# Optimization experiments

Measured on AMD Instinct MI355X. Metric: run time of the kernel, lower is better.

Reference implementation:

```python
import jax, jax.numpy as jnp
from jax import lax

D_MODEL = 1024
BATCH = 4
SEQ = 8192
DEPTH = 2

PLE_DIM = 256
NSA_HEADS = 8
NSA_HEAD_DIM = 64
NSA_GROUPS = 2
NSA_Q_PER_GROUP = NSA_HEADS // NSA_GROUPS
CMP_BLOCK = 32
CMP_STRIDE = 16
CMP_HIDDEN = 4 * NSA_HEAD_DIM
SLC_BLOCK = 64
N_SELECT = 16
WINDOW = 512
Q_BLOCK = 128
RET_HEADS = 4
RET_HEAD_DIM = 128
RET_CHUNK = 128
ROPE_BASE = 10000.0
D_FF = 4 * D_MODEL
EPS = 1e-6
MASK_VALUE = -1e30
FORCE_SCORE = 1e4

NSA_Q_W = NSA_HEADS * NSA_HEAD_DIM
NSA_KV_W = NSA_GROUPS * NSA_HEAD_DIM
NSA_GATE_W = 3 * NSA_HEADS
RET_W = RET_HEADS * RET_HEAD_DIM
IN_SPLITS = (NSA_Q_W, NSA_KV_W, NSA_KV_W, NSA_KV_W, NSA_KV_W, NSA_KV_W, NSA_KV_W, NSA_GATE_W,
             RET_W, RET_W, RET_W, RET_W, D_MODEL, D_MODEL)
D_IN = sum(IN_SPLITS)


def split_cols(z, sizes):
    out = []
    off = 0
    for s in sizes:
        out.append(z[..., off:off + s])
        off += s
    return out


def rmsnorm(x, g):
    xf = x.astype(jnp.float32)
    y = xf * lax.rsqrt(jnp.mean(xf * xf, axis=-1, keepdims=True) + EPS)
    return (y * g.astype(jnp.float32)).astype(x.dtype)


def rms_noaffine(x):
    xf = x.astype(jnp.float32)
    return xf * lax.rsqrt(jnp.mean(xf * xf, axis=-1, keepdims=True) + EPS)


def masked_softmax(s, mask):
    s = jnp.where(mask, s, MASK_VALUE)
    m = jnp.max(s, axis=-1, keepdims=True)
    e = jnp.exp(s - m) * mask
    return e / jnp.maximum(jnp.sum(e, axis=-1, keepdims=True), 1e-30)


def rope(x, pos):
    half = x.shape[-1] // 2
    inv = ROPE_BASE ** (-jnp.arange(half, dtype=jnp.float32) / half)
    ang = pos[:, None] * inv[None, :]
    cos = jnp.cos(ang)[:, None, :]
    sin = jnp.sin(ang)[:, None, :]
    x1 = x[..., :half].astype(jnp.float32)
    x2 = x[..., half:].astype(jnp.float32)
    return jnp.concatenate([x1 * cos - x2 * sin, x1 * sin + x2 * cos], axis=-1)


def nsa_mixer(q_in, kc_in, vc_in, ks_in, vs_in, kw_in, vw_in, gate_logits,
              qn_g, kn_g, pos_k, pos_v, w1_k, w2_k, w1_v, w2_v):
    B, S = q_in.shape[:2]
    G, Hg, dh = NSA_GROUPS, NSA_Q_PER_GROUP, NSA_HEAD_DIM
    dtype = q_in.dtype
    scale = dh ** -0.5
    q = rmsnorm(q_in.reshape(B, S, G, Hg, dh).transpose(0, 2, 3, 1, 4), qn_g)

    def kv_heads(z):
        return z.reshape(B, S, G, dh).transpose(0, 2, 1, 3)

    k_c, v_c = kv_heads(kc_in), kv_heads(vc_in)
    k_s, v_s = rmsnorm(kv_heads(ks_in), kn_g), kv_heads(vs_in)
    k_w, v_w = rmsnorm(kv_heads(kw_in), kn_g), kv_heads(vw_in)
    gates = jax.nn.sigmoid(gate_logits.astype(jnp.float32)).reshape(B, S, 3, G, Hg).transpose(0, 3, 4, 1, 2)

    nc = S // CMP_STRIDE
    starts = jnp.arange(nc) * CMP_STRIDE
    idx = jnp.minimum(starts[:, None] + jnp.arange(CMP_BLOCK)[None, :], S - 1)
    cmp_end = starts + CMP_BLOCK - 1

    def compress(z, pos, w1, w2):
        zb = (z[:, :, idx] + pos).reshape(B, G, nc, CMP_BLOCK * dh)
        return jax.nn.gelu(zb @ w1) @ w2

    k_cmp = rmsnorm(compress(k_c, pos_k, w1_k, w2_k), kn_g)
    v_cmp = compress(v_c, pos_v, w1_v, w2_v)

    ns = S // SLC_BLOCK
    n_sel = min(N_SELECT, ns)
    ratio = SLC_BLOCK // CMP_STRIDE
    k_blk = k_s.reshape(B, G, ns, SLC_BLOCK, dh)
    v_blk = v_s.reshape(B, G, ns, SLC_BLOCK, dh)
    b_ix = jnp.arange(B)[:, None, None, None]
    g_ix = jnp.arange(G)[None, :, None, None]

    pad = ((0, 0), (0, 0), (WINDOW, 0), (0, 0))
    k_w_pad = jnp.pad(k_w, pad)
    v_w_pad = jnp.pad(v_w, pad)

    def query_block(c):
        q0 = c * Q_BLOCK
        qc = lax.dynamic_slice_in_dim(q, q0, Q_BLOCK, axis=3)
        gc = lax.dynamic_slice_in_dim(gates, q0, Q_BLOCK, axis=3)
        t = q0 + jnp.arange(Q_BLOCK)

        s = jnp.einsum('bghqd,bgnd->bghqn', qc, k_cmp).astype(jnp.float32) * scale
        p_cmp = masked_softmax(s, cmp_end[None, :] <= t[:, None])
        o_cmp = jnp.einsum('bghqn,bgnd->bghqd', p_cmp.astype(dtype), v_cmp)

        imp = jnp.sum(p_cmp, axis=2).reshape(B, G, Q_BLOCK, ns, ratio)
        imp_blk = jnp.sum(imp, axis=-1) + jnp.pad(imp[..., :-1, -1], ((0, 0), (0, 0), (0, 0), (1, 0)))
        blk = jnp.arange(ns)[None, :]
        cur = (t // SLC_BLOCK)[:, None]
        forced = (blk == 0) | (blk == cur) | (blk == cur - 1)
        score = jnp.where(forced, FORCE_SCORE, imp_blk)
        score = jnp.where(blk > cur, MASK_VALUE, score)
        _, sel = lax.top_k(score, n_sel)
        ks = k_blk[b_ix, g_ix, sel]
        vs = v_blk[b_ix, g_ix, sel]
        kpos = sel[..., None] * SLC_BLOCK + jnp.arange(SLC_BLOCK)
        smask = (kpos <= t[:, None, None]).reshape(B, G, Q_BLOCK, n_sel * SLC_BLOCK)[:, :, None]
        s = jnp.einsum('bghqd,bgqnkd->bghqnk', qc, ks).astype(jnp.float32) * scale
        p_slc = masked_softmax(s.reshape(B, G, Hg, Q_BLOCK, n_sel * SLC_BLOCK), smask)
        o_slc = jnp.einsum('bghqnk,bgqnkd->bghqd',
                           p_slc.reshape(B, G, Hg, Q_BLOCK, n_sel, SLC_BLOCK).astype(dtype), vs)

        kw = lax.dynamic_slice_in_dim(k_w_pad, q0, Q_BLOCK + WINDOW, axis=2)
        vw = lax.dynamic_slice_in_dim(v_w_pad, q0, Q_BLOCK + WINDOW, axis=2)
        wpos = q0 - WINDOW + jnp.arange(Q_BLOCK + WINDOW)
        dist = t[:, None] - wpos[None, :]
        wmask = (dist >= 0) & (dist < WINDOW) & (wpos[None, :] >= 0)
        s = jnp.einsum('bghqd,bgkd->bghqk', qc, kw).astype(jnp.float32) * scale
        p_win = masked_softmax(s, wmask)
        o_win = jnp.einsum('bghqk,bgkd->bghqd', p_win.astype(dtype), vw)

        return gc[..., 0:1] * o_cmp + gc[..., 1:2] * o_slc + gc[..., 2:3] * o_win

    out = lax.map(query_block, jnp.arange(S // Q_BLOCK))
    return out.transpose(1, 0, 4, 2, 3, 5).reshape(B, S, NSA_Q_W).astype(dtype)


def retention(q_in, k_in, v_in, g_in):
    B, S = q_in.shape[:2]
    H, dk, C = RET_HEADS, RET_HEAD_DIM, RET_CHUNK
    dtype = q_in.dtype
    pos = jnp.arange(S, dtype=jnp.float32)
    q = rope(q_in.reshape(B, S, H, dk), pos)
    k = rope(k_in.reshape(B, S, H, dk), pos) * (dk ** -0.5)
    v = v_in.reshape(B, S, H, dk).astype(jnp.float32)
    nch = S // C

    def chunks(z):
        return z.reshape(B, nch, C, H, dk).transpose(0, 3, 1, 2, 4)

    qc, kc, vc = chunks(q), chunks(k), chunks(v)
    gamma = 1.0 - 2.0 ** (-5.0 - jnp.arange(H, dtype=jnp.float32))
    lg = jnp.log(gamma)
    n = jnp.arange(C, dtype=jnp.float32)
    diff = n[:, None] - n[None, :]
    decay = jnp.where(diff >= 0, jnp.exp(lg[:, None, None] * jnp.maximum(diff, 0.0)), 0.0)
    xi = jnp.exp(lg[:, None] * (n + 1.0))[None, :, None, :, None]
    zeta = jnp.exp(lg[:, None] * (C - 1.0 - n))[None, :, None, :, None]
    g_chunk = jnp.exp(lg * C)[None, :, None, None]

    inner = jnp.einsum('bhcnd,bhcmd->bhcnm', qc, kc) * decay[None, :, None]
    inner = jnp.einsum('bhcnm,bhcme->bhcne', inner, vc)
    kv = jnp.einsum('bhcmd,bhcme->cbhde', kc * zeta, vc)

    def step(R, kv_c):
        return g_chunk * R + kv_c, R

    _, R_prev = lax.scan(step, jnp.zeros((B, H, dk, dk), jnp.float32), kv)
    cross = jnp.einsum('bhcnd,cbhde->bhcne', qc * xi, R_prev)
    y = rms_noaffine(inner + cross)
    y = y.transpose(0, 2, 3, 1, 4).reshape(B, S, RET_W)
    return (jax.nn.silu(g_in.astype(jnp.float32)) * y).astype(dtype)


def setup_inputs(seed: int = 0) -> dict:
    key = jax.random.key(seed)
    ks = jax.random.split(key, 21)
    f32 = jnp.float32

    def nrm(k, shape, scale):
        return jax.random.normal(k, shape, f32) * scale

    def gain(k, shape):
        return 1.0 + 0.1 * jax.random.normal(k, shape, f32)

    dh = NSA_HEAD_DIM
    return {
        "x": nrm(ks[0], (BATCH, SEQ, D_MODEL), 1.0),
        "p": nrm(ks[1], (DEPTH, BATCH, SEQ, PLE_DIM), 1.0),
        "norm_mix": gain(ks[2], (DEPTH, D_MODEL)),
        "w_in": nrm(ks[3], (DEPTH, D_MODEL, D_IN), D_MODEL ** -0.5),
        "nsa_q_norm": gain(ks[4], (DEPTH, dh)),
        "nsa_k_norm": gain(ks[5], (DEPTH, dh)),
        "cmp_pos_k": nrm(ks[6], (DEPTH, CMP_BLOCK, dh), 0.1),
        "cmp_pos_v": nrm(ks[7], (DEPTH, CMP_BLOCK, dh), 0.1),
        "cmp_w1_k": nrm(ks[8], (DEPTH, CMP_BLOCK * dh, CMP_HIDDEN), (CMP_BLOCK * dh) ** -0.5),
        "cmp_w2_k": nrm(ks[9], (DEPTH, CMP_HIDDEN, dh), CMP_HIDDEN ** -0.5),
        "cmp_w1_v": nrm(ks[10], (DEPTH, CMP_BLOCK * dh, CMP_HIDDEN), (CMP_BLOCK * dh) ** -0.5),
        "cmp_w2_v": nrm(ks[11], (DEPTH, CMP_HIDDEN, dh), CMP_HIDDEN ** -0.5),
        "w_up_nsa": nrm(ks[12], (DEPTH, NSA_Q_W, D_MODEL), NSA_Q_W ** -0.5),
        "w_up_ret": nrm(ks[13], (DEPTH, RET_W, D_MODEL), RET_W ** -0.5),
        "w_out": nrm(ks[14], (DEPTH, D_MODEL, D_MODEL), D_MODEL ** -0.5),
        "norm_mlp": gain(ks[15], (DEPTH, D_MODEL)),
        "w_ff1": nrm(ks[16], (DEPTH, D_MODEL, D_FF), D_MODEL ** -0.5),
        "w_ff2": nrm(ks[17], (DEPTH, D_FF, D_MODEL), D_FF ** -0.5),
        "norm_ple": gain(ks[18], (DEPTH, D_MODEL)),
        "w_ple": nrm(ks[19], (DEPTH, PLE_DIM, D_MODEL), PLE_DIM ** -0.5),
        "w_ple_gate": nrm(ks[20], (DEPTH, D_MODEL, D_MODEL), D_MODEL ** -0.5),
    }


def reference(x, p, norm_mix, w_in, nsa_q_norm, nsa_k_norm, cmp_pos_k, cmp_pos_v,
              cmp_w1_k, cmp_w2_k, cmp_w1_v, cmp_w2_v, w_up_nsa, w_up_ret, w_out,
              norm_mlp, w_ff1, w_ff2, norm_ple, w_ple, w_ple_gate):
    for i in range(DEPTH):
        h = rmsnorm(x, norm_mix[i])
        z = h @ w_in[i]
        (q_a, kc, vc, ks_, vs_, kw, vw, g_nsa, rq, rk, rv, rg, merge_a, merge_b) = split_cols(z, IN_SPLITS)
        y_a = nsa_mixer(q_a, kc, vc, ks_, vs_, kw, vw, g_nsa, nsa_q_norm[i], nsa_k_norm[i],
                        cmp_pos_k[i], cmp_pos_v[i], cmp_w1_k[i], cmp_w2_k[i], cmp_w1_v[i], cmp_w2_v[i]) @ w_up_nsa[i]
        y_b = retention(rq, rk, rv, rg) @ w_up_ret[i]
        mix = jax.nn.sigmoid(merge_a) * y_a + jax.nn.sigmoid(merge_b) * y_b
        x = x + mix @ w_out[i]
        h = rmsnorm(x, norm_mlp[i])
        x = x + jnp.square(jax.nn.relu(h @ w_ff1[i])) @ w_ff2[i]
        gate = jax.nn.sigmoid(rmsnorm(x, norm_ple[i]) @ w_ple_gate[i])
        x = x + gate * (p[i] @ w_ple[i])
    return x
```

## Files before the change

kernel.hip:

```cpp
#include <hip/hip_runtime.h>
#include <hip/hip_cooperative_groups.h>
#include <cstdio>
#include <cstdint>
namespace cg = cooperative_groups;

typedef __attribute__((ext_vector_type(8))) short bf16x8;
typedef __attribute__((ext_vector_type(4))) float f32x4;
typedef unsigned short bf16_t;
typedef __attribute__((ext_vector_type(4))) unsigned u32x4;
#define DI __device__ __forceinline__

#define T_TOK 32768
#define SEQ 8192
#define DM 1024
#define ZS 5400
#define C_Q 0
#define C_KC 512
#define C_VC 640
#define C_KS 768
#define C_VS 896
#define C_KW 1024
#define C_VW 1152
#define C_GT 1280
#define C_RQ 1304
// ... 473 lines not shown
  bf16_t* kcmp = (bf16_t*)(p.ws + O_KCMP);
  bf16_t* vcmpT = (bf16_t*)(p.ws + O_VCMPT);
  const float* kn = p.nsa_k_norm + layer * 64;
  for (int item = gw; item < 8192; item += nw) {
    const int kv = item >> 12, row = item & 4095;
    const bf16_t* hrow = hid + ((size_t)kv * 4096 + row) * 256;
    const float* w2 = (kv ? p.cmp_w2_v : p.cmp_w2_k) + (size_t)layer * 256 * 64;
    float acc = 0.f;
    for (int k8 = 0; k8 < 32; ++k8) {
      uint4 hv = *(const uint4*)(hrow + k8 * 8);
      const float* wr = w2 + (size_t)(k8 * 8) * 64 + lane;
      acc += bflo(hv.x) * wr[0];
      acc += bfhi(hv.x) * wr[64];
      acc += bflo(hv.y) * wr[128];
      acc += bfhi(hv.y) * wr[192];
      acc += bflo(hv.z) * wr[256];
      acc += bfhi(hv.z) * wr[320];
      acc += bflo(hv.w) * wr[384];
      acc += bfhi(hv.w) * wr[448];
    }
    if (kv == 0) {
      float ss = wave_sum(acc * acc, lane);
      float rs = rsqrtf(ss * (1.f / 64.f) + 1e-6f);
      kcmp[(size_t)row * 64 + lane] = f2bf(acc * rs * kn[lane]);
    } else {
      const int bg = row >> 9, c = row & 511;
      vcmpT[((size_t)(bg * 64 + lane)) * 512 + c] = f2bf(acc);
    }
  }
  const int gtid = VBID * 256 + tid_;
  const int gthreads = NVB * 256;
  for (int idx = gtid; idx < 65536; idx += gthreads) {
    const int d4 = idx & 31, e = (idx >> 5) & 127, h = (idx >> 12) & 3, b = idx >> 14;
    const float lg2 = log2f(1.f - exp2f(-5.f - (float)h));
    const float gch = exp2f(lg2 * 128.f);
    float r0 = 0.f, r1 = 0.f, r2 = 0.f, r3 = 0.f;
    bf16_t* ptr = z + ((size_t)(b * SEQ + e)) * ZS + C_RV + h * 128 + d4 * 4;
    for (int c0 = 0; c0 < 64; c0 += 16) {
      typedef __attribute__((ext_vector_type(2))) unsigned u32x2;
      u32x2 v[16];
#pragma unroll
      for (int i = 0; i < 16; ++i) v[i] = *(const u32x2*)(ptr + (size_t)(c0 + i) * 128 * ZS);
#pragma unroll
      for (int i = 0; i < 16; ++i) {
        u32x2 o;
        o.x = pack2(r0, r1);
        o.y = pack2(r2, r3);
        *(u32x2*)(ptr + (size_t)(c0 + i) * 128 * ZS) = o;
        r0 = gch * r0 + bflo(v[i].x);
        r1 = gch * r1 + bfhi(v[i].x);
        r2 = gch * r2 + bflo(v[i].y);
        r3 = gch * r3 + bfhi(v[i].y);
      }
    }
  }
}


DI void tile64_gload(int tid, u32x4& r0, u32x4& r1, const bf16_t* base, size_t stride) {
  {
    int idx = tid;
    int row = idx >> 3, ch = idx & 7;
    r0 = *(const u32x4*)(base + (size_t)row * stride + ch * 8);
  }
  {
    int idx = tid + 256;
    int row = idx >> 3, ch = idx & 7;
    r1 = *(const u32x4*)(base + (size_t)row * stride + ch * 8);
  }
}
DI void tile64_sstore(int tid, bf16_t* dst, const u32x4& r0, const u32x4& r1) {
  {
    int idx = tid;
    int row = idx >> 3, ch = idx & 7;
    *(u32x4*)(dst + row * 64 + ((ch ^ ((row >> 1) & 7)) << 3)) = r0;
  }
  {
    int idx = tid + 256;
    int row = idx >> 3, ch = idx & 7;
    *(u32x4*)(dst + row * 64 + ((ch ^ ((row >> 1) & 7)) << 3)) = r1;
  }
}

struct AttnSt { f32x4 O[2][4]; float m[2]; float l[2]; };

template <int MODE, bool FX>
DI void attn_compute(const int lane, const bf16_t* Ks, const bf16_t* Vs, const bf16x8 (&qf)[2][2], AttnSt& st, const float (&invl)[2],
                     int lo, int hi, float (&impA)[4], float (&impE)[4], const float CL) {
  const int quad = lane >> 4, col = lane & 15;
  f32x4 S[4][2];
#pragma unroll
  for (int kt = 0; kt < 4; ++kt)
#pragma unroll
    for (int hh = 0; hh < 2; ++hh) S[kt][hh] = f32x4{0.f, 0.f, 0.f, 0.f};
#pragma unroll
  for (int ks = 0; ks < 2; ++ks) {
#pragma unroll
    for (int kt = 0; kt < 4; ++kt) {
      int row = kt * 16 + col;
      bf16x8 kf = *(const bf16x8*)(Ks + row * 64 + (((ks * 4 + quad) ^ ((row >> 1) & 7)) << 3));
#pragma unroll
      for (int hh = 0; hh < 2; ++hh) S[kt][hh] = mfma16(kf, qf[hh][ks], S[kt][hh]);
    }
  }
  bf16x8 pf[2][2];
  const bool full = (lo <= 0) && (hi >= 63);
  const bool none = (hi < 0) || (lo > 63) || (hi < lo);
  if (__all(full || none)) {
    constexpr float L2E = 1.4426950408889634f;
#pragma unroll
    for (int hh = 0; hh < 2; ++hh) {
      float mL;
      float il = 1.f;
      if (FX) {
        mL = full ? CL : 1e30f;
        if (MODE == 1) il = invl[hh];
      } else if (MODE != 1) {
        float mx = -1e30f;
#pragma unroll
        for (int kt = 0; kt < 4; ++kt)
#pragma unroll
          for (int j = 0; j < 4; ++j) mx = fmaxf(mx, S[kt][hh][j]);
        mx = full ? mx : -1e30f;
        mx = fmaxf(mx, shx(mx, 16, lane));
        mx = fmaxf(mx, shx(mx, 32, lane));
        const float m_new = fmaxf(st.m[hh], mx);
        const float alpha = __expf(st.m[hh] - m_new);
        st.m[hh] = m_new;
        st.l[hh] *= alpha;
        if (MODE == 2) {
#pragma unroll
          for (int dt = 0; dt < 4; ++dt) st.O[hh][dt] *= alpha;
        }
        mL = full ? m_new * L2E : 1e30f;
      } else {
        mL = full ? st.m[hh] * L2E : 1e30f;
        il = invl[hh];
      }
      float rs = 0.f;
#pragma unroll
      for (int kt = 0; kt < 4; ++kt) {
        float a = 0.f;
#pragma unroll
        for (int j = 0; j < 4; ++j) {
          float pv = __builtin_amdgcn_exp2f(fmaf(S[kt][hh][j], L2E, -mL));
          if (MODE == 1) pv *= il;
          S[kt][hh][j] = pv;
          a += pv;
        }
        rs += a;
        if (MODE == 1) {
          impA[kt] += a;
          impE[kt] += S[kt][hh][3];
        }
      }
      if (MODE != 1) st.l[hh] += rs;
      if (MODE != 0) {
#pragma unroll
        for (int c = 0; c < 2; ++c)
          pf[hh][c] = mk8(pack2(S[2 * c][hh][0], S[2 * c][hh][1]), pack2(S[2 * c][hh][2], S[2 * c][hh][3]),
                          pack2(S[2 * c + 1][hh][0], S[2 * c + 1][hh][1]), pack2(S[2 * c + 1][hh][2], S[2 * c + 1][hh][3]));
      }
    }
  } else {
#pragma unroll
  for (int hh = 0; hh < 2; ++hh) {
    if (FX) {
      constexpr float L2E = 1.4426950408889634f;
      const float il = (MODE == 1) ? invl[hh] : 1.f;
      float rs = 0.f;
#pragma unroll
      for (int kt = 0; kt < 4; ++kt) {
        float a = 0.f;
#pragma unroll
        for (int j = 0; j < 4; ++j) {
          const int kl = kt * 16 + quad * 4 + j;
          const bool v = (kl >= lo) && (kl <= hi);
          float pv = v ? __builtin_amdgcn_exp2f(fmaf(S[kt][hh][j], L2E, -CL)) : 0.f;
          if (MODE == 1) pv *= il;
          S[kt][hh][j] = pv;
          a += pv;
        }
        rs += a;
        if (MODE == 1) {
          impA[kt] += a;
          impE[kt] += S[kt][hh][3];
        }
      }
      if (MODE != 1) st.l[hh] += rs;
      if (MODE != 0) {
#pragma unroll
        for (int c = 0; c < 2; ++c)
          pf[hh][c] = mk8(pack2(S[2 * c][hh][0], S[2 * c][hh][1]), pack2(S[2 * c][hh][2], S[2 * c][hh][3]),
                          pack2(S[2 * c + 1][hh][0], S[2 * c + 1][hh][1]), pack2(S[2 * c + 1][hh][2], S[2 * c + 1][hh][3]));
      }
      continue;
    }
    float mx = -1e30f;
#pragma unroll
    for (int kt = 0; kt < 4; ++kt)
#pragma unroll
      for (int j = 0; j < 4; ++j) {
        int kl = kt * 16 + quad * 4 + j;
        bool v = (kl >= lo) && (kl <= hi);
        float sv = v ? S[kt][hh][j] : -1e30f;
        S[kt][hh][j] = sv;
        mx = fmaxf(mx, sv);
      }
    if (MODE != 1) {
      mx = fmaxf(mx, shx(mx, 16, lane));
      mx = fmaxf(mx, shx(mx, 32, lane));
      float m_new = fmaxf(st.m[hh], mx);
      float alpha = __expf(st.m[hh] - m_new);
      st.m[hh] = m_new;
      float rs = 0.f;
#pragma unroll
      for (int kt = 0; kt < 4; ++kt)
#pragma unroll
        for (int j = 0; j < 4; ++j) {
          float sv = S[kt][hh][j];
          float pv = (sv > -1e29f) ? __expf(sv - m_new) : 0.f;
          rs += pv;
          S[kt][hh][j] = pv;
        }
      st.l[hh] = st.l[hh] * alpha + rs;
      if (MODE == 2) {
#pragma unroll
        for (int dt = 0; dt < 4; ++dt) st.O[hh][dt] *= alpha;
      }
    } else {
      const float mh = st.m[hh], il = invl[hh];
#pragma unroll
      for (int kt = 0; kt < 4; ++kt) {
        float a = 0.f;
#pragma unroll
        for (int j = 0; j < 4; ++j) {
          float sv = S[kt][hh][j];
          float pv = (sv > -1e29f) ? __expf(sv - mh) * il : 0.f;
          S[kt][hh][j] = pv;
          a += pv;
        }
        impA[kt] += a;
        impE[kt] += S[kt][hh][3];
      }
    }
    if (MODE != 0) {
#pragma unroll
      for (int c = 0; c < 2; ++c)
        pf[hh][c] = mk8(pack2(S[2 * c][hh][0], S[2 * c][hh][1]), pack2(S[2 * c][hh][2], S[2 * c][hh][3]),
                        pack2(S[2 * c + 1][hh][0], S[2 * c + 1][hh][1]), pack2(S[2 * c + 1][hh][2], S[2 * c + 1][hh][3]));
    }
  }
  }
  if (MODE != 0) {
#pragma unroll
    for (int dt = 0; dt < 4; ++dt) {
      const int row = dt * 16 + col;
      const int sw = (row >> 1) & 7;
#pragma unroll
      for (int c = 0; c < 2; ++c) {
        uint2 a = *(const uint2*)(Vs + row * 64 + (((4 * c + (quad >> 1)) ^ sw) << 3) + (quad & 1) * 4);
        uint2 b = *(const uint2*)(Vs + row * 64 + (((4 * c + 2 + (quad >> 1)) ^ sw) << 3) + (quad & 1) * 4);
        bf16x8 vf = mk8(a.x, a.y, b.x, b.y);
#pragma unroll
        for (int hh = 0; hh < 2; ++hh) st.O[hh][dt] = mfma16(vf, pf[hh][c], st.O[hh][dt]);
      }
    }
  }
}

DI void st_reset(AttnSt& st) {
#pragma unroll
  for (int h = 0; h < 2; ++h) {
    st.m[h] = -1e30f;
    st.l[h] = 0.f;
#pragma unroll
    for (int dt = 0; dt < 4; ++dt) st.O[h][dt] = f32x4{0.f, 0.f, 0.f, 0.f};
  }
}

template <bool FIRST>
DI void nsa_flush(const int quad, bf16_t* optr, const AttnSt& st, const float (&sc)[2]) {
#pragma unroll
  for (int h = 0; h < 2; ++h)
#pragma unroll
    for (int dt = 0; dt < 4; ++dt) {
      uint2* q = (uint2*)(optr + h * 64 + dt * 16 + quad * 4);
      f32x4 o = st.O[h][dt] * sc[h];
      if (!FIRST) {
        uint2 pv = *q;
        o[0] += bflo(pv.x); o[1] += bfhi(pv.x); o[2] += bflo(pv.y); o[3] += bfhi(pv.y);
      }
      uint2 u;
      u.x = pack2(o[0], o[1]);
      u.y = pack2(o[2], o[3]);
      *q = u;
    }
}

template <bool FX>
DI void nsa_tile(const Params& p, int b, int g, int tile, bf16_t* lds, const float CL) {
  const int tid = TID(), lane = tid & 63, w = tid >> 6, quad = lane >> 4, col = lane & 15;
  const int cur = tile;
  const int tok = tile * 64 + w * 16 + col;
  bf16_t* z = (bf16_t*)(p.ws + O_Z);
  const bf16_t* kcmp = (const bf16_t*)(p.ws + O_KCMP) + (size_t)(b * 2 + g) * 512 * 64;
  const bf16_t* vcmpT = (const bf16_t*)(p.ws + O_VCMPT) + (size_t)(b * 2 + g) * 64 * 512;
  const bf16_t* vsT = (const bf16_t*)(p.ws + O_VST) + (size_t)(b * 2 + g) * 64 * TS;
  const bf16_t* vwT = (const bf16_t*)(p.ws + O_VWT) + (size_t)(b * 2 + g) * 64 * TS;
  const bf16_t* zb = z + (size_t)b * SEQ * ZS;
  const bf16_t* ztok = z + ((size_t)(b * SEQ + tok)) * ZS;
  bf16_t* otok = (bf16_t*)(p.ws + O_ONSA) + ((size_t)(b * SEQ + tok)) * 512 + g * 256;
  bf16_t* Ks = lds;
  bf16_t* Vs = lds + 4096;
  float* impl = (float*)(lds + 8192);

  AttnSt st;
  float invl[2] = {0.f, 0.f};
  float dA[4] = {0.f, 0.f, 0.f, 0.f}, dE[4] = {0.f, 0.f, 0.f, 0.f};
  u32x4 rk0, rk1, rv0, rv1;
  bf16x8 qf[2][2];

  const int ncs = (cur < 16) ? 1 : (cur >> 4) + 1;
  const int chi = (tok >= 31) ? ((tok - 31) >> 4) : -1;

  for (int hp = 0; hp < 2; ++hp) {
#pragma unroll
    for (int hh = 0; hh < 2; ++hh)
#pragma unroll
      for (int ks = 0; ks < 2; ++ks) qf[hh][ks] = *(const bf16x8*)(ztok + C_Q + g * 256 + (hp * 2 + hh) * 64 + ks * 32 + quad * 8);
    st_reset(st);
    tile64_gload(tid, rk0, rk1, kcmp, 64);
    for (int s = 0; s < ncs; ++s) {
      __syncthreads();
      tile64_sstore(tid, Ks, rk0, rk1);
      __syncthreads();
      if (s + 1 < ncs) tile64_gload(tid, rk0, rk1, kcmp + (size_t)(s + 1) * 4096, 64);
      attn_compute<0, FX>(lane, Ks, Vs, qf, st, invl, 0, chi - s * 64, dA, dE, CL);
    }
#pragma unroll
    for (int h = 0; h < 2; ++h) {
      float l = st.l[h];
      l += shx(l, 16, lane);
      l += shx(l, 32, lane);
      invl[h] = (l > 0.f) ? 1.f / l : 0.f;
    }
    {
      float carry = 0.f;
      tile64_gload(tid, rk0, rk1, kcmp, 64);
      tile64_gload(tid, rv0, rv1, vcmpT, 512);
      for (int s = 0; s < ncs; ++s) {
        float iA[4] = {0.f, 0.f, 0.f, 0.f}, iE[4] = {0.f, 0.f, 0.f, 0.f};
        __syncthreads();
        tile64_sstore(tid, Ks, rk0, rk1);
        tile64_sstore(tid, Vs, rv0, rv1);
        __syncthreads();
        if (s + 1 < ncs) {
          tile64_gload(tid, rk0, rk1, kcmp + (size_t)(s + 1) * 4096, 64);
// ... 9 lines not shown
          if (hp == 0) *slot = val; else *slot += val;
        }
      }
    }
    {
      float sc[2];
#pragma unroll
      for (int h = 0; h < 2; ++h) sc[h] = sigmoidf(bf2f(ztok[C_GT + 0 * 8 + g * 4 + hp * 2 + h]));
      nsa_flush<true>(quad, otok + hp * 128, st, sc);
    }
  }

  uint32_t sw0, sw1, sw2, sw3;
  {
    uint32_t key[32];
#pragma unroll
    for (int i = 0; i < 32; ++i) {
      int j = i * 4 + quad;
      float sc = (i < ncs * 4) ? impl[i * 256 + tid] : 0.f;
      if (j == 0 || j == cur || j == cur - 1) sc = 1e4f;
      uint32_t k = (__float_as_uint(sc) & ~127u) | (uint32_t)(127 - j);
      key[i] = (j > cur) ? 0u : k;
    }
    uint32_t prev = 0xFFFFFFFFu;
    for (int r = 0; r < 16; ++r) {
      uint32_t mx = 0u;
#pragma unroll
      for (int i = 0; i < 32; ++i) {
        uint32_t k = key[i];
        k = (k < prev) ? k : 0u;
        mx = (k > mx) ? k : mx;
      }
      uint32_t o = shxu(mx, 16, lane);
      mx = (o > mx) ? o : mx;
      o = shxu(mx, 32, lane);
      mx = (o > mx) ? o : mx;
      prev = mx;
    }
    sw0 = 0u; sw1 = 0u; sw2 = 0u; sw3 = 0u;
#pragma unroll
    for (int i = 0; i < 32; ++i) {
      bool sel = (key[i] != 0u) && (key[i] >= prev);
      uint32_t bit = sel ? (1u << ((i & 7) * 4 + quad)) : 0u;
      if ((i >> 3) == 0) sw0 |= bit;
      else if ((i >> 3) == 1) sw1 |= bit;
      else if ((i >> 3) == 2) sw2 |= bit;
      else sw3 |= bit;
    }
    sw0 |= shxu(sw0, 16, lane); sw0 |= shxu(sw0, 32, lane);
    sw1 |= shxu(sw1, 16, lane); sw1 |= shxu(sw1, 32, lane);
    sw2 |= shxu(sw2, 16, lane); sw2 |= shxu(sw2, 32, lane);
    sw3 |= shxu(sw3, 16, lane); sw3 |= shxu(sw3, 32, lane);
  }

  for (int hp = 0; hp < 2; ++hp) {
#pragma unroll
    for (int hh = 0; hh < 2; ++hh)
#pragma unroll
      for (int ks = 0; ks < 2; ++ks) qf[hh][ks] = *(const bf16x8*)(ztok + C_Q + g * 256 + (hp * 2 + hh) * 64 + ks * 32 + quad * 8);
    st_reset(st);
    {
      const bf16_t* kb = zb + C_KS + g * 64;
      tile64_gload(tid, rk0, rk1, kb, ZS);
      tile64_gload(tid, rv0, rv1, vsT, TS);
      for (int s = 0; s <= cur; ++s) {
        __syncthreads();
        tile64_sstore(tid, Ks, rk0, rk1);
        tile64_sstore(tid, Vs, rv0, rv1);
        __syncthreads();
        if (s < cur) {
          tile64_gload(tid, rk0, rk1, kb + (size_t)(s + 1) * 64 * ZS, ZS);
          tile64_gload(tid, rv0, rv1, vsT + (s + 1) * 64, TS);
        }
        uint32_t wsel = (s < 32) ? sw0 : (s < 64) ? sw1 : (s < 96) ? sw2 : sw3;
        bool sel = (wsel >> (s & 31)) & 1u;
        int hi = sel ? (tok - s * 64) : -1;
        if (__any(hi >= 0)) attn_compute<2, FX>(lane, Ks, Vs, qf, st, invl, 0, hi, dA, dE, CL);
      }
    }
    {
      float sc[2];
#pragma unroll
      for (int h = 0; h < 2; ++h) {
        float l = st.l[h];
        l += shx(l, 16, lane);
        l += shx(l, 32, lane);
        sc[h] = (l > 0.f) ? sigmoidf(bf2f(ztok[C_GT + 1 * 8 + g * 4 + hp * 2 + h])) / l : 0.f;
      }
      nsa_flush<false>(quad, otok + hp * 128, st, sc);
    }
    st_reset(st);
    {
      const bf16_t* kb = zb + C_KW + g * 64;
      const int s0 = (cur >= 8) ? cur - 8 : 0;
      tile64_gload(tid, rk0, rk1, kb + (size_t)s0 * 64 * ZS, ZS);
      tile64_gload(tid, rv0, rv1, vwT + s0 * 64, TS);
      for (int s = s0; s <= cur; ++s) {
        __syncthreads();
        tile64_sstore(tid, Ks, rk0, rk1);
        tile64_sstore(tid, Vs, rv0, rv1);
        __syncthreads();
        if (s < cur) {
          tile64_gload(tid, rk0, rk1, kb + (size_t)(s + 1) * 64 * ZS, ZS);
          tile64_gload(tid, rv0, rv1, vwT + (s + 1) * 64, TS);
        }
        attn_compute<2, FX>(lane, Ks, Vs, qf, st, invl, tok - 511 - s * 64, tok - s * 64, dA, dE, CL);
      }
    }
    {
      float sc[2];
#pragma unroll
      for (int h = 0; h < 2; ++h) {
        float l = st.l[h];
        l += shx(l, 16, lane);
        l += shx(l, 32, lane);
        sc[h] = (l > 0.f) ? sigmoidf(bf2f(ztok[C_GT + 2 * 8 + g * 4 + hp * 2 + h])) / l : 0.f;
      }
      nsa_flush<false>(quad, otok + hp * 128, st, sc);
    }
  }
}

DI void load128(int tid, bf16_t* lds, const bf16_t* base, size_t stride) {
  u32x4 r[8];
#pragma unroll
  for (int i = 0; i < 8; ++i) {
    int idx = tid + 256 * i;
    int row = idx >> 4, ch = idx & 15;
    r[i] = *(const u32x4*)(base + (size_t)row * stride + ch * 8);
  }
#pragma unroll
  for (int i = 0; i < 8; ++i) {
    int idx = tid + 256 * i;
    int row = idx >> 4, ch = idx & 15;
    *(u32x4*)(lds + row * 128 + ((ch ^ (row & 15)) << 3)) = r[i];
  }
}

DI void ret_tile(const Params& p, int b, int h, int c, bf16_t* lds) {
  const int tid = TID(), lane = tid & 63, w = tid >> 6, quad = lane >> 4, col = lane & 15;
  const float lg2 = log2f(1.f - exp2f(-5.f - (float)h));
  bf16_t* z = (bf16_t*)(p.ws + O_Z);
  const bf16_t* rvT = (const bf16_t*)(p.ws + O_RVT);
  bf16_t* zc = z + ((size_t)(b * SEQ + c * 128)) * ZS;
  bf16x8 qf[2][4];
#pragma unroll
  for (int nt = 0; nt < 2; ++nt)
#pragma unroll
    for (int ks = 0; ks < 4; ++ks) {
      int n = 32 * w + nt * 16 + col;
      qf[nt][ks] = *(const bf16x8*)(zc + (size_t)n * ZS + C_RQ + h * 128 + ks * 32 + quad * 8);
    }
  f32x4 acc[8][2];
#pragma unroll
  for (int et = 0; et < 8; ++et)
#pragma unroll
    for (int nt = 0; nt < 2; ++nt) acc[et][nt] = f32x4{0.f, 0.f, 0.f, 0.f};
  __syncthreads();
  load128(tid, lds, zc + C_RV + h * 128, ZS);
  __syncthreads();
#pragma unroll
  for (int ks = 0; ks < 4; ++ks)
#pragma unroll
    for (int et = 0; et < 8; ++et) {
      int row = et * 16 + col;
      bf16x8 af = *(const bf16x8*)(lds + row * 128 + (((ks * 4 + quad) ^ (row & 15)) << 3));
#pragma unroll
      for (int nt = 0; nt < 2; ++nt) acc[et][nt] = mfma16(af, qf[nt][ks], acc[et][nt]);
    }
#pragma unroll
  for (int nt = 0; nt < 2; ++nt) {
    int n = 32 * w + nt * 16 + col;
    float xi = exp2f(lg2 * (float)(n + 1));
#pragma unroll
    for (int et = 0; et < 8; ++et) acc[et][nt] *= xi;
  }
  __syncthreads();
  load128(tid, lds, zc + C_RK + h * 128, ZS);
  __syncthreads();
  bf16x8 pf[2][4];
#pragma unroll
  for (int nt = 0; nt < 2; ++nt) {
    f32x4 s[8];
#pragma unroll
    for (int mt = 0; mt < 8; ++mt) s[mt] = f32x4{0.f, 0.f, 0.f, 0.f};
#pragma unroll
    for (int ks = 0; ks < 4; ++ks)
#pragma unroll
      for (int mt = 0; mt < 8; ++mt) {
        if (mt <= 2 * w + 1) {
          int row = mt * 16 + col;
          bf16x8 af = *(const bf16x8*)(lds + row * 128 + (((ks * 4 + quad) ^ (row & 15)) << 3));
          s[mt] = mfma16(af, qf[nt][ks], s[mt]);
        }
      }
    const int n = 32 * w + nt * 16 + col;
#pragma unroll
    for (int c2 = 0; c2 < 4; ++c2) {
// ... 103 lines not shown
  __syncthreads();
  g8_load(ra, rb, a, lda, b, ldb, 0, lrow, lch);
  g8_store(L, ra, rb, lrow, lch);
  __syncthreads();
  for (int kb = 0; kb < nkb; ++kb) {
    const int s = kb & 1;
    const int k1 = (kb + 1 < nkb) ? kb + 1 : kb;
    g8_load(ra, rb, a, lda, b, ldb, k1, lrow, lch);
    __builtin_amdgcn_sched_barrier(0);
    g8_compute(acc, L + s * 32768, wm, wn, lane);
    g8_store(L + (s ^ 1) * 32768, ra, rb, lrow, lch);
    __syncthreads();
  }
}
DI void zero_acc8(f32x4 (&acc)[8][4]) {
#pragma unroll
  for (int i = 0; i < 8; ++i)
#pragma unroll
    for (int j = 0; j < 4; ++j) acc[i][j] = f32x4{0.f, 0.f, 0.f, 0.f};
}
template <class F>
DI void gemm8_epi_staged(f32x4 (&acc)[8][4], int m0, int n0, bf16_t* L, F f, bf16_t* dst, size_t ld, int nmax) {
  const int tid = TID8(), lane = tid & 63, w = tid >> 6;
  const int wm = w >> 2, wn = w & 3;
#pragma unroll
  for (int half = 0; half < 2; ++half) {
    if (wm == half) {
#pragma unroll
      for (int i = 0; i < 8; ++i)
#pragma unroll
        for (int j = 0; j < 4; ++j) {
          const int ml = i * 16 + (lane & 15);
          const int nl = wn * 64 + j * 16 + (lane >> 4) * 4;
          f32x4 a = acc[i][j];
          f(m0 + half * 128 + ml, n0 + nl, a);
          uint2 u;
          u.x = pack2(a[0], a[1]);
          u.y = pack2(a[2], a[3]);
          *(uint2*)(L + ml * 264 + nl) = u;
        }
    }
    __syncthreads();
#pragma unroll
    for (int it = 0; it < 8; ++it) {
      const int idx = tid + 512 * it;
      const int row = idx >> 5, ch = idx & 31;
      const u32x4 v = *(const u32x4*)(L + row * 264 + ch * 8);
      const int n = n0 + ch * 8;
      if (n < nmax) *(u32x4*)(dst + (size_t)(m0 + half * 128 + row) * ld + n) = v;
    }
    __syncthreads();
  }
}
DI void gemm8_epi_resid(f32x4 (&acc)[8][4], int m0, int n0, int ntile8, bf16_t* L, const float* xin, float* out, bf16_t* xb, float* rowpart) {
  const int tid = TID8(), lane = tid & 63, w = tid >> 6;
  const int wm = w >> 2, wn = w & 3;
  float* red = (float*)L;
#pragma unroll
  for (int i = 0; i < 8; ++i) {
    const int ml = wm * 128 + i * 16 + (lane & 15);
    const size_t rowoff = (size_t)(m0 + ml) * DM;
    float ss = 0.f;
#pragma unroll
    for (int j = 0; j < 4; ++j) {
      const int n = n0 + wn * 64 + j * 16 + (lane >> 4) * 4;
      const float4 xv = *(const float4*)(xin + rowoff + n);
      const float o0 = xv.x + acc[i][j][0], o1 = xv.y + acc[i][j][1], o2 = xv.z + acc[i][j][2], o3 = xv.w + acc[i][j][3];
      *(float4*)(out + rowoff + n) = make_float4(o0, o1, o2, o3);
      ss += o0 * o0 + o1 * o1 + o2 * o2 + o3 * o3;
      uint2 u;
      u.x = pack2(o0, o1);
      u.y = pack2(o2, o3);
      *(uint2*)(xb + rowoff + n) = u;
    }
    ss += shx(ss, 16, lane);
    ss += shx(ss, 32, lane);
    if ((lane >> 4) == 0) red[wn * 256 + ml] = ss;
  }
  __syncthreads();
  {
    const int row = tid & 255, h = tid >> 8;
    rowpart[(size_t)(ntile8 * 2 + h) * T_TOK + m0 + row] = red[(2 * h) * 256 + row] + red[(2 * h + 1) * 256 + row];
  }
}
DI void row_rs8(float (&rsv)[8], const float* rowpart, int m0) {
  const int tid = TID8(), lane = tid & 63, wm = tid >> 8;
#pragma unroll
  for (int i = 0; i < 8; ++i) {
    const int m = m0 + wm * 128 + i * 16 + (lane & 15);
    float s = 0.f;
#pragma unroll
    for (int t = 0; t < 8; ++t) s += rowpart[(size_t)t * T_TOK + m];
    rsv[i] = rsqrtf(s * (1.f / 1024.f) + 1e-6f);
  }
}
DI void scale_rows8(f32x4 (&acc)[8][4], const float (&rsv)[8]) {
#pragma unroll
  for (int i = 0; i < 8; ++i)
#pragma unroll
    for (int j = 0; j < 4; ++j) acc[i][j] *= rsv[i];
}
#define GEMM8_TILE_LOOP(NT8)                                                            \
  for (int q_ = (int)(blockIdx.x >> 3), per_ = (int)(gridDim.x >> 3), xcd_ = (int)(blockIdx.x & 7), mt = 0, ntile = 0; \
       q_ < 16 * (NT8) && ((mt = (((xcd_ + 8 * (q_ / (4 * (NT8)))) << 2) + ((q_ % (4 * (NT8))) & 3)), ntile = ((q_ % (4 * (NT8))) >> 2)), true); \
       q_ += per_)

#define XB_TMO      128
#define XB_XCNT(j)  (256  + 64 * (j))
#define XB_XSUB(j)  (1280 + 64 * (j))
#define XB_XGEN(j)  (2304 + 64 * (j))
#define XB_TOP      3328
#define XB_TOPGEN   3392
#define XB_SPIN_CAP (1u << 20)
DI unsigned xb_ld(unsigned* p) { return __hip_atomic_load(p, __ATOMIC_RELAXED, __HIP_MEMORY_SCOPE_AGENT); }
DI unsigned xb_add(unsigned* p, unsigned v) { return __hip_atomic_fetch_add(p, v, __ATOMIC_RELAXED, __HIP_MEMORY_SCOPE_AGENT); }
DI unsigned xb_xcc_id() { return (unsigned)__builtin_amdgcn_s_getreg((3 << 11) | 20) & 0xFu; }
#define XB_SPIN(cond, bar) do { unsigned _sp = 0; while (cond) { __builtin_amdgcn_s_sleep(1); \
    if ((++_sp & 255u) == 0u) { if (xb_ld(&(bar)[XB_TMO])) break; if (_sp > XB_SPIN_CAP) { atomicAdd(&(bar)[XB_TMO], 1u); break; } } } } while (0)

DI void xcd_barrier(unsigned* bar, const unsigned x, const unsigned nloc, const unsigned nx) {
  asm volatile("s_waitcnt vmcnt(0)" ::: "memory");
  __syncthreads();
  if (threadIdx.x == 0) {
    __builtin_amdgcn_s_waitcnt(0);
    const unsigned old = xb_add(&bar[XB_XSUB(x)], 1u);
    const unsigned gen = old / nloc;
    if (old + 1u == (gen + 1u) * nloc) {
      __builtin_amdgcn_fence(__ATOMIC_RELEASE, "agent");
      asm volatile("s_waitcnt vmcnt(0)" ::: "memory");
      const unsigned og = xb_add(&bar[XB_TOP], 1u);
      const unsigned tg = og / nx;
      if (og + 1u == (tg + 1u) * nx) xb_add(&bar[XB_TOPGEN], 1u);
      else XB_SPIN(xb_ld(&bar[XB_TOPGEN]) == tg, bar);
      __builtin_amdgcn_fence(__ATOMIC_ACQUIRE, "agent");
      xb_add(&bar[XB_XGEN(x)], 1u);
      asm volatile("s_waitcnt vmcnt(0)" ::: "memory");
    } else {
      XB_SPIN(xb_ld(&bar[XB_XGEN(x)]) == gen, bar);
      __builtin_amdgcn_fence(__ATOMIC_ACQUIRE, "agent");
      asm volatile("s_waitcnt vmcnt(0)" ::: "memory");
    }
  }
  __syncthreads();
}

__global__ void __launch_bounds__(512, 2) mega(Params p) {
  extern __shared__ __attribute__((aligned(16))) bf16_t lds_all[];
  bf16_t* lds = lds_all + HALF() * 32768;
  cg::grid_group grid = cg::this_grid();
  const int nb = NVB;
  bf16_t* wt = (bf16_t*)(p.ws + O_WT);
  bf16_t* z = (bf16_t*)(p.ws + O_Z);
  bf16_t* hbuf = (bf16_t*)(p.ws + O_VST);
  bf16_t* ubuf = z;
  bf16_t* p16 = (bf16_t*)(p.ws + O_KVD);
  float* rowpart = (float*)(p.ws + O_RP);
  bf16_t* hid = (bf16_t*)(p.ws + O_HID);
  const float* bias = (const float*)(p.ws + O_BIAS);

  unsigned* bar = (unsigned*)(p.ws + O_BAR);
  const unsigned xb_x = xb_xcc_id();
  if (threadIdx.x == 0) (void)xb_add(&bar[XB_XCNT(xb_x)], 1u);
  unsigned xb_nloc = 1u, xb_nx = 1u;

  for (int layer = 0; layer < 2; ++layer) {
    const bf16_t* wl = wt;
// ... 28 lines not shown
    post_z(p, layer);
    xcd_barrier(bar, xb_x, xb_nloc, xb_nx);

    for (int u_ = (int)blockIdx.x, t = 0; (u_ < 64 || u_ - 64 < 512) && ((t = (u_ < 64) ? 2 * u_ + HALF() : 128 + 2 * (u_ - 64) + HALF()), true); u_ = (u_ < 64) ? 1 << 20 : u_ + (int)gridDim.x - 64) {
      f32x4 acc[4][4];
      zero_acc(acc);
      if (t < 128) {
        const int kv = t >> 6, mt = (t >> 1) & 31, ntile = t & 1;
        const int m0 = mt * 128, n0 = ntile * 128;
        const bf16_t* kvd = (const bf16_t*)(p.ws + O_KVD) + (size_t)kv * 8 * SEQ * 64;
        auto ap = [&](int r, int kb) -> const bf16_t* {
          int row = m0 + r;
          int bg = row >> 9, c = row & 511;
          int tk = 16 * c + kb;
          tk = tk > (SEQ - 1) ? (SEQ - 1) : tk;
          return kvd + ((size_t)(bg * SEQ + tk)) * 64;
        };
        gemm_accum(acc, ap, RowPtr{wl + (kv ? W_C1V : W_C1K) + (size_t)n0 * 2048, 2048}, 32, lds);
        const float* bs = bias + kv * 256;
        bf16_t* hd = hid + (size_t)kv * 4096 * 256;
        gemm_epi(acc, m0, n0, [&](int m, int n, f32x4& a) {
          float o[4];
#pragma unroll
          for (int j = 0; j < 4; ++j) {
            float xv = a[j] + bs[n + j];
            float y = 0.7978845608028654f * (xv + 0.044715f * xv * xv * xv);
            float th = 1.f - 2.f / (__expf(2.f * y) + 1.f);
            o[j] = 0.5f * xv * (1.f + th);
          }
          uint2 u;
          u.x = pack2(o[0], o[1]);
          u.y = pack2(o[2], o[3]);
          *(uint2*)(hd + (size_t)m * 256 + n) = u;
        });
      } else {
        const int idx = t - 128;
        const int c = idx & 63, bh = idx >> 6;
        const bf16_t* rvT = (const bf16_t*)(p.ws + O_RVT) + ((size_t)bh * 128) * TS + c * 128;
        const bf16_t* kzT = (const bf16_t*)(p.ws + O_KZT) + ((size_t)bh * 128) * TS + c * 128;
        gemm_accum(acc, RowPtr{rvT, TS}, RowPtr{kzT, TS}, 2, lds);
        bf16_t* dst = z + ((size_t)((bh >> 2) * SEQ + c * 128)) * ZS + C_RV + (bh & 3) * 128;
        gemm_epi_staged(acc, 0, 0, lds, [&](int, int, f32x4&) {}, dst, ZS, 128);
      }
    }
    xcd_barrier(bar, xb_x, xb_nloc, xb_nx);

    phase4b(p, layer);
    {
      const float* pl = p.p + (size_t)layer * T_TOK * 256;
      const int gtid = VBID * 256 + TID();
      const int gthreads = nb * 256;
      for (int i = gtid; i < T_TOK * 32; i += gthreads) {
        float4 a = ((const float4*)pl)[2 * i], b2 = ((const float4*)pl)[2 * i + 1];
        ((uint4*)p16)[i] = make_uint4(pack2(a.x, a.y), pack2(a.z, a.w), pack2(b2.x, b2.y), pack2(b2.z, b2.w));
      }
    }
    xcd_barrier(bar, xb_x, xb_nloc, xb_nx);

    float nsa_c;
    {
      const int ln = TID() & 63;
      float gq = fabsf(p.nsa_q_norm[layer * 64 + ln]), gk = fabsf(p.nsa_k_norm[layer * 64 + ln]);
#pragma unroll
      for (int o = 32; o > 0; o >>= 1) {
        gq = fmaxf(gq, shx(gq, o, ln));
        gk = fmaxf(gk, shx(gk, o, ln));
      }
      nsa_c = 8.f * gq * gk;
    }
    const bool nsa_fx = nsa_c < 30.f;
    const float nsa_cl = nsa_c * 1.4426950408889634f;
    for (int t = VBID; t < 2048; t += nb) {
      if (t < 1024) {
        const int tile = (t < 512) ? 127 - (t >> 3) : ((t - 512) >> 3), bg = t & 7;
        if (nsa_fx) nsa_tile<true>(p, bg >> 1, bg & 1, tile, lds, nsa_cl);
        else nsa_tile<false>(p, bg >> 1, bg & 1, tile, lds, 0.f);
      } else {
        const int idx = t - 1024;
        ret_tile(p, idx >> 8, (idx >> 6) & 3, idx & 63, lds);
      }
    }
    xcd_barrier(bar, xb_x, xb_nloc, xb_nx);

    GEMM_TILE_LOOP(8) {
      const int m0 = mt * 128, n0 = ntile * 128;
      f32x4 acc[4][4];
      zero_acc(acc);
      gemm_accum(acc, RowPtr{(const bf16_t*)(p.ws + O_ONSA) + (size_t)m0 * 512, 512}, RowPtr{wl + W_UPA + (size_t)n0 * 512, 512}, 8, lds);
      gemm_epi(acc, m0, n0, [&](int m, int n, f32x4& a) {
        uint2 ua = *(const uint2*)(z + (size_t)m * ZS + C_MA + n);
        uint2 ub = *(const uint2*)(z + (size_t)m * ZS + C_MB + n);
        a[0] *= sigmoidf(bflo(ua.x)) / sigmoidf(bflo(ub.x));
        a[1] *= sigmoidf(bfhi(ua.x)) / sigmoidf(bfhi(ub.x));
        a[2] *= sigmoidf(bflo(ua.y)) / sigmoidf(bflo(ub.y));
        a[3] *= sigmoidf(bfhi(ua.y)) / sigmoidf(bfhi(ub.y));
      });
      gemm_accum(acc, RowPtr{z + (size_t)m0 * ZS + C_RQ, ZS}, RowPtr{wl + W_UPR + (size_t)n0 * 512, 512}, 8, lds);
      gemm_epi_staged(acc, m0, n0, lds, [&](int m, int n, f32x4& a) {
        uint2 ub = *(const uint2*)(z + (size_t)m * ZS + C_MB + n);
        a[0] *= sigmoidf(bflo(ub.x)); a[1] *= sigmoidf(bfhi(ub.x));
        a[2] *= sigmoidf(bflo(ub.y)); a[3] *= sigmoidf(bfhi(ub.y));
      }, z + C_RK, ZS, 1024);
    }
    xcd_barrier(bar, xb_x, xb_nloc, xb_nx);

    GEMM8_TILE_LOOP(4) {
      const int m0 = mt * 256, n0 = ntile * 256;
      f32x4 acc8[8][4];
      zero_acc8(acc8);
      gemm8_accum(acc8, z + (size_t)m0 * ZS + C_RK, ZS, wl + W_OUT + (size_t)n0 * 1024, 1024, 16, lds_all);
      gemm8_epi_resid(acc8, m0, n0, ntile, lds_all, xin, p.out, hbuf, rowpart);
    }
    xcd_barrier(bar, xb_x, xb_nloc, xb_nx);

    GEMM8_TILE_LOOP(16) {
      const int m0 = mt * 256, n0 = ntile * 256;
      f32x4 acc8[8][4];
      zero_acc8(acc8);
      float rsv[8];
      row_rs8(rsv, rowpart, m0);
      gemm8_accum(acc8, hbuf + (size_t)m0 * DM, DM, wl + W_FF1 + (size_t)n0 * 1024, 1024, 16, lds_all);
      scale_rows8(acc8, rsv);
      gemm8_epi_staged(acc8, m0, n0, lds_all, [&](int, int, f32x4& a) {
        float r0 = fmaxf(a[0], 0.f), r1 = fmaxf(a[1], 0.f), r2 = fmaxf(a[2], 0.f), r3 = fmaxf(a[3], 0.f);
        a[0] = r0 * r0; a[1] = r1 * r1; a[2] = r2 * r2; a[3] = r3 * r3;
      }, ubuf, 4096, 4096);
    }
    xcd_barrier(bar, xb_x, xb_nloc, xb_nx);

    GEMM8_TILE_LOOP(4) {
      const int m0 = mt * 256, n0 = ntile * 256;
      f32x4 acc8[8][4];
      zero_acc8(acc8);
      gemm8_accum(acc8, ubuf + (size_t)m0 * 4096, 4096, wl + W_FF2 + (size_t)n0 * 4096, 4096, 64, lds_all);
      gemm8_epi_resid(acc8, m0, n0, ntile, lds_all, p.out, p.out, hbuf, rowpart);
    }
    xcd_barrier(bar, xb_x, xb_nloc, xb_nx);

    GEMM_TILE_LOOP(8) {
      const int m0 = mt * 128, n0 = ntile * 128;
      f32x4 acc[4][4];
      zero_acc(acc);
      gemm_accum(acc, RowPtr{p16 + (size_t)m0 * 256, 256}, RowPtr{wl + W_PLE + (size_t)n0 * 256, 256}, 4, lds);
      bf16_t* ppb = z + (size_t)T_TOK * 256;
      gemm_epi_staged(acc, m0, n0, lds, [&](int, int, f32x4&) {}, ppb, DM, 1024);
      zero_acc(acc);
      float rsv[4];
      row_rs(rsv, rowpart, m0);
      gemm_accum(acc, RowPtr{hbuf + (size_t)m0 * DM, DM}, RowPtr{wl + W_PG + (size_t)n0 * 1024, 1024}, 16, lds);
      scale_rows(acc, rsv);
      gemm_epi(acc, m0, n0, [&](int m, int n, f32x4& a) {
        uint2 pv = *(const uint2*)(ppb + (size_t)m * DM + n);
        float4* o = (float4*)(p.out + (size_t)m * DM + n);
        float4 xv = *o;
        *o = make_float4(xv.x + sigmoidf(a[0]) * bflo(pv.x), xv.y + sigmoidf(a[1]) * bfhi(pv.x),
                         xv.z + sigmoidf(a[2]) * bflo(pv.y), xv.w + sigmoidf(a[3]) * bfhi(pv.y));
      });
    }
    xcd_barrier(bar, xb_x, xb_nloc, xb_nx);
  }
}

extern "C" void kernel_launch(void* const* d_in, const int* in_sizes, int n_in,
                              void* d_out, int out_size, void* d_ws, size_t ws_size,
                              hipStream_t stream) {
  static int grid_blocks = 0;
  if (!grid_blocks) {
    int dev = 0, cus = 0, per_cu = 0;
    hipGetDevice(&dev);
    hipDeviceGetAttribute(&cus, hipDeviceAttributeMultiprocessorCount, dev);
    hipFuncSetAttribute((const void*)mega, hipFuncAttributeMaxDynamicSharedMemorySize, DYN_LDS);
    hipOccupancyMaxActiveBlocksPerMultiprocessor(&per_cu, mega, 512, DYN_LDS);
    if (per_cu > 1) per_cu = 1;
    if (per_cu < 1) per_cu = 1;
    grid_blocks = cus * per_cu;
  }
  if (ws_size < WS_NEED) {
    fprintf(stderr, "workspace too small: %zu < %llu\n", ws_size, (unsigned long long)WS_NEED);
    return;
  }
  Params p{};
  p.x = (const float*)d_in[0]; p.p = (const float*)d_in[1]; p.norm_mix = (const float*)d_in[2]; p.w_in = (const float*)d_in[3];
  p.nsa_q_norm = (const float*)d_in[4]; p.nsa_k_norm = (const float*)d_in[5]; p.cmp_pos_k = (const float*)d_in[6];
  p.cmp_pos_v = (const float*)d_in[7]; p.cmp_w1_k = (const float*)d_in[8]; p.cmp_w2_k = (const float*)d_in[9];
  p.cmp_w1_v = (const float*)d_in[10]; p.cmp_w2_v = (const float*)d_in[11]; p.w_up_nsa = (const float*)d_in[12];
  p.w_up_ret = (const float*)d_in[13]; p.w_out = (const float*)d_in[14]; p.norm_mlp = (const float*)d_in[15];
  p.w_ff1 = (const float*)d_in[16]; p.w_ff2 = (const float*)d_in[17]; p.norm_ple = (const float*)d_in[18];
  p.w_ple = (const float*)d_in[19]; p.w_ple_gate = (const float*)d_in[20];
  p.out = (float*)d_out; p.ws = (char*)d_ws;
  hipMemsetAsync((char*)d_ws + O_BAR, 0, BAR_BYTES, stream);
  void* args[] = {&p};
  hipError_t e = hipLaunchCooperativeKernel((void*)mega, dim3(grid_blocks), dim3(512), args, DYN_LDS, stream);
  if (e != hipSuccess) fprintf(stderr, "cooperative launch failed: %s (grid %d)\n", hipGetErrorString(e), grid_blocks);
}
```

Baseline: 5.633 ms.

## Use 256x256 GEMM tiles for up-proj and PLE, MFMA row-sum in NSA

Moves the merge up-projection GEMM and the PLE/gate GEMM from 128x128 tiles onto the larger 256x256 gemm8 tile path, adding a plain gemm8_epi helper for the epilogues. This raises operand reuse and cuts the number of tile iterations. Separately, in the selected and sliding-window branches of the fixed-max attention path, the softmax denominator is now computed with an MFMA against a ones vector instead of scalar sums plus cross-lane shuffles. That trades a few shuffles for extra MFMA work and more accumulator registers, which may lower occupancy.

```diff
diff --git a/kernel.hip b/kernel.hip
--- a/kernel.hip
+++ b/kernel.hip
@@ -579,7 +579,7 @@
   }
 }
 
-struct AttnSt { f32x4 O[2][4]; float m[2]; float l[2]; };
+struct AttnSt { f32x4 O[2][4]; f32x4 L[2]; float m[2]; float l[2]; };
 
 template <int MODE, bool FX>
 DI void attn_compute(const int lane, const bf16_t* Ks, const bf16_t* Vs, const bf16x8 (&qf)[2][2], AttnSt& st, const float (&invl)[2],
@@ -651,7 +651,7 @@
           impE[kt] += S[kt][hh][3];
         }
       }
-      if (MODE != 1) st.l[hh] += rs;
+      if (MODE != 1 && !(FX && MODE == 2)) st.l[hh] += rs;
       if (MODE != 0) {
 #pragma unroll
         for (int c = 0; c < 2; ++c)
@@ -684,7 +684,7 @@
           impE[kt] += S[kt][hh][3];
         }
       }
-      if (MODE != 1) st.l[hh] += rs;
+      if (MODE != 1 && !(FX && MODE == 2)) st.l[hh] += rs;
       if (MODE != 0) {
 #pragma unroll
         for (int c = 0; c < 2; ++c)
@@ -763,6 +763,13 @@
         for (int hh = 0; hh < 2; ++hh) st.O[hh][dt] = mfma16(vf, pf[hh][c], st.O[hh][dt]);
       }
     }
+    if (FX && MODE == 2) {
+      const bf16x8 ones = mk8(0x3F803F80u, 0x3F803F80u, 0x3F803F80u, 0x3F803F80u);
+#pragma unroll
+      for (int c = 0; c < 2; ++c)
+#pragma unroll
+        for (int hh = 0; hh < 2; ++hh) st.L[hh] = mfma16(ones, pf[hh][c], st.L[hh]);
+    }
   }
 }
 
@@ -771,6 +778,7 @@
   for (int h = 0; h < 2; ++h) {
     st.m[h] = -1e30f;
     st.l[h] = 0.f;
+    st.L[h] = f32x4{0.f, 0.f, 0.f, 0.f};
 #pragma unroll
     for (int dt = 0; dt < 4; ++dt) st.O[h][dt] = f32x4{0.f, 0.f, 0.f, 0.f};
   }
@@ -946,9 +954,14 @@
       float sc[2];
 #pragma unroll
       for (int h = 0; h < 2; ++h) {
-        float l = st.l[h];
-        l += shx(l, 16, lane);
-        l += shx(l, 32, lane);
+        float l;
+        if (FX) {
+          l = st.L[h][0];
+        } else {
+          l = st.l[h];
+          l += shx(l, 16, lane);
+          l += shx(l, 32, lane);
+        }
         sc[h] = (l > 0.f) ? sigmoidf(bf2f(ztok[C_GT + 1 * 8 + g * 4 + hp * 2 + h])) / l : 0.f;
       }
       nsa_flush<false>(quad, otok + hp * 128, st, sc);
@@ -975,9 +988,14 @@
       float sc[2];
 #pragma unroll
       for (int h = 0; h < 2; ++h) {
-        float l = st.l[h];
-        l += shx(l, 16, lane);
-        l += shx(l, 32, lane);
+        float l;
+        if (FX) {
+          l = st.L[h][0];
+        } else {
+          l = st.l[h];
+          l += shx(l, 16, lane);
+          l += shx(l, 32, lane);
+        }
         sc[h] = (l > 0.f) ? sigmoidf(bf2f(ztok[C_GT + 2 * 8 + g * 4 + hp * 2 + h])) / l : 0.f;
       }
       nsa_flush<false>(quad, otok + hp * 128, st, sc);
@@ -1247,6 +1265,19 @@
     const int row = tid & 255, h = tid >> 8;
     rowpart[(size_t)(ntile8 * 2 + h) * T_TOK + m0 + row] = red[(2 * h) * 256 + row] + red[(2 * h + 1) * 256 + row];
   }
+}
+template <class E>
+DI void gemm8_epi(f32x4 (&acc)[8][4], int m0, int n0, E e) {
+  const int tid = TID8(), lane = tid & 63, w = tid >> 6;
+  const int wm = w >> 2, wn = w & 3;
+#pragma unroll
+  for (int i = 0; i < 8; ++i)
+#pragma unroll
+    for (int j = 0; j < 4; ++j) {
+      const int m = m0 + wm * 128 + i * 16 + (lane & 15);
+      const int n = n0 + wn * 64 + j * 16 + (lane >> 4) * 4;
+      e(m, n, acc[i][j]);
+    }
 }
 DI void row_rs8(float (&rsv)[8], const float* rowpart, int m0) {
   const int tid = TID8(), lane = tid & 63, wm = tid >> 8;
@@ -1441,12 +1472,12 @@
     }
     xcd_barrier(bar, xb_x, xb_nloc, xb_nx);
 
-    GEMM_TILE_LOOP(8) {
-      const int m0 = mt * 128, n0 = ntile * 128;
-      f32x4 acc[4][4];
-      zero_acc(acc);
-      gemm_accum(acc, RowPtr{(const bf16_t*)(p.ws + O_ONSA) + (size_t)m0 * 512, 512}, RowPtr{wl + W_UPA + (size_t)n0 * 512, 512}, 8, lds);
-      gemm_epi(acc, m0, n0, [&](int m, int n, f32x4& a) {
+    GEMM8_TILE_LOOP(4) {
+      const int m0 = mt * 256, n0 = ntile * 256;
+      f32x4 acc8[8][4];
+      zero_acc8(acc8);
+      gemm8_accum(acc8, (const bf16_t*)(p.ws + O_ONSA) + (size_t)m0 * 512, 512, wl + W_UPA + (size_t)n0 * 512, 512, 8, lds_all);
+      gemm8_epi(acc8, m0, n0, [&](int m, int n, f32x4& a) {
         uint2 ua = *(const uint2*)(z + (size_t)m * ZS + C_MA + n);
         uint2 ub = *(const uint2*)(z + (size_t)m * ZS + C_MB + n);
         a[0] *= sigmoidf(bflo(ua.x)) / sigmoidf(bflo(ub.x));
@@ -1454,8 +1485,8 @@
         a[2] *= sigmoidf(bflo(ua.y)) / sigmoidf(bflo(ub.y));
         a[3] *= sigmoidf(bfhi(ua.y)) / sigmoidf(bfhi(ub.y));
       });
-      gemm_accum(acc, RowPtr{z + (size_t)m0 * ZS + C_RQ, ZS}, RowPtr{wl + W_UPR + (size_t)n0 * 512, 512}, 8, lds);
-      gemm_epi_staged(acc, m0, n0, lds, [&](int m, int n, f32x4& a) {
+      gemm8_accum(acc8, z + (size_t)m0 * ZS + C_RQ, ZS, wl + W_UPR + (size_t)n0 * 512, 512, 8, lds_all);
+      gemm8_epi_staged(acc8, m0, n0, lds_all, [&](int m, int n, f32x4& a) {
         uint2 ub = *(const uint2*)(z + (size_t)m * ZS + C_MB + n);
         a[0] *= sigmoidf(bflo(ub.x)); a[1] *= sigmoidf(bfhi(ub.x));
         a[2] *= sigmoidf(bflo(ub.y)); a[3] *= sigmoidf(bfhi(ub.y));
@@ -1496,19 +1527,19 @@
     }
     xcd_barrier(bar, xb_x, xb_nloc, xb_nx);
 
-    GEMM_TILE_LOOP(8) {
-      const int m0 = mt * 128, n0 = ntile * 128;
-      f32x4 acc[4][4];
-      zero_acc(acc);
-      gemm_accum(acc, RowPtr{p16 + (size_t)m0 * 256, 256}, RowPtr{wl + W_PLE + (size_t)n0 * 256, 256}, 4, lds);
+    GEMM8_TILE_LOOP(4) {
+      const int m0 = mt * 256, n0 = ntile * 256;
+      f32x4 acc8[8][4];
+      zero_acc8(acc8);
+      gemm8_accum(acc8, p16 + (size_t)m0 * 256, 256, wl + W_PLE + (size_t)n0 * 256, 256, 4, lds_all);
       bf16_t* ppb = z + (size_t)T_TOK * 256;
-      gemm_epi_staged(acc, m0, n0, lds, [&](int, int, f32x4&) {}, ppb, DM, 1024);
-      zero_acc(acc);
-      float rsv[4];
-      row_rs(rsv, rowpart, m0);
-      gemm_accum(acc, RowPtr{hbuf + (size_t)m0 * DM, DM}, RowPtr{wl + W_PG + (size_t)n0 * 1024, 1024}, 16, lds);
-      scale_rows(acc, rsv);
-      gemm_epi(acc, m0, n0, [&](int m, int n, f32x4& a) {
+      gemm8_epi_staged(acc8, m0, n0, lds_all, [&](int, int, f32x4&) {}, ppb, DM, 1024);
+      zero_acc8(acc8);
+      float rsv[8];
+      row_rs8(rsv, rowpart, m0);
+      gemm8_accum(acc8, hbuf + (size_t)m0 * DM, DM, wl + W_PG + (size_t)n0 * 1024, 1024, 16, lds_all);
+      scale_rows8(acc8, rsv);
+      gemm8_epi(acc8, m0, n0, [&](int m, int n, f32x4& a) {
         uint2 pv = *(const uint2*)(ppb + (size_t)m * DM + n);
         float4* o = (float4*)(p.out + (size_t)m * DM + n);
         float4 xv = *o;
```

Result: no change. 5.561 ms (-1.3%).
